# Performance work log

Measured on AMD Instinct MI355X. Metric: run time of the kernel, lower is better.

Reference implementation:

```python
"""Hybrid decoder trunk: DEPTH layers of a Hymba-style parallel-head-group block.

Each layer is macaron-style:
  x += 0.5 * g0 * SwiGLU(adaRMSNorm0(x))
  x += g1 * W_out[ concat( DilatedAttn(h1), ShortGatedConv(h1) ) ],  h1 = adaRMSNorm1(x)
  x += 0.5 * g2 * SwiGLU(adaRMSNorm2(x))
where adaRMSNorm_i(x) = RMSNorm(x) * (1 + scale_i(c)) + shift_i(c) and (shift, scale, gate)
come from a per-layer linear map of silu(c).
One combined input projection feeds both mixers: q|k|v for the attention head group and
B|C|u for the short-conv channel group.
Dilated attention (LongNet mixture of dilations, causal, NoPE, QK-norm): every attention
head evaluates three branches (window, dilation) in {(128,1),(512,4),(2048,16)}; query t
attends to t, t-d, t-2d, ... down to t-window (keys gathered by stride via a residue-class
reshape, then a banded 128-block sliding window). Branch outputs are combined with weights
proportional to their softmax denominators.
Short conv: y = B * conv3(C * u), causal depthwise width-3 convolution over positions.

Inputs:  x (BATCH, SEQ, D_MODEL), c (BATCH, D_MODEL), stacked per-layer weights.
Output:  (BATCH, SEQ, D_MODEL).
"""
import jax, jax.numpy as jnp
from jax import lax

D_MODEL = 1024
BATCH = 4
SEQ = 8192
DEPTH = 2

ATTN_WIDTH = D_MODEL // 2
HEAD_DIM = 64
N_ATTN_HEADS = ATTN_WIDTH // HEAD_DIM
CONV_WIDTH = D_MODEL - ATTN_WIDTH
CONV_K = 3
DILATED_BRANCHES = ((128, 1), (512, 4), (2048, 16))
BLOCK = 128
D_FF = 2816
N_SUB = 3
N_MOD = 3
IN_COLS = 3 * ATTN_WIDTH + 3 * CONV_WIDTH
EPS = 1e-6
NEG = -1e30


def _rmsnorm(x, g):
    xf = x.astype(jnp.float32)
    y = xf * lax.rsqrt(jnp.mean(xf * xf, axis=-1, keepdims=True) + EPS)
    return (y * g.astype(jnp.float32)).astype(x.dtype)


def _band_attention(q, k, v, span):
    """Causal sliding window over a (strided) sequence: query i sees keys i-span..i.
    q, k, v: (N, L, H, hd), L a multiple of BLOCK, span <= BLOCK.
    Returns normalised output (N, L, H, hd) and log softmax denominator (N, L, H) in f32."""
    n, L, h, hd = q.shape
    nb = L // BLOCK
    qb = q.reshape(n, nb, BLOCK, h, hd)
    kb = k.reshape(n, nb, BLOCK, h, hd)
    vb = v.reshape(n, nb, BLOCK, h, hd)
    zk = jnp.zeros_like(kb[:, :1])
    k2 = jnp.concatenate([jnp.concatenate([zk, kb[:, :-1]], axis=1), kb], axis=2)
    v2 = jnp.concatenate([jnp.concatenate([zk, vb[:, :-1]], axis=1), vb], axis=2)
    s = jnp.einsum('nbqhd,nbkhd->nbhqk', qb, k2).astype(jnp.float32) * (hd ** -0.5)
    qi = jnp.arange(BLOCK)[:, None] + BLOCK
    kj = jnp.arange(2 * BLOCK)[None, :]
    dist = qi - kj
    band = (dist >= 0) & (dist <= span)
    blk = jnp.arange(nb)[:, None, None]
    mask = band[None] & ((blk > 0) | (kj[None] >= BLOCK))
    s = jnp.where(mask[None, :, None], s, NEG)
    m = jnp.max(s, axis=-1, keepdims=True)
    p = jnp.exp(s - m)
    l = jnp.sum(p, axis=-1, keepdims=True)
    o = jnp.einsum('nbhqk,nbkhd->nbqhd', (p / l).astype(v.dtype), v2)
    lse = (m + jnp.log(l))[..., 0]
    return o.reshape(n, L, h, hd), lse.transpose(0, 1, 3, 2).reshape(n, L, h)


def _dilated_branch(q, k, v, window, dilation):
    """Query t attends to t - j*dilation, j = 0..window/dilation. Keys gathered by stride:
    positions t = m*dilation + r are regrouped by residue r, giving a dense sliding window
    on each strided subsequence."""
    b, s, h, hd = q.shape
    L = s // dilation
    Lp = -(-L // BLOCK) * BLOCK

    def to_res(t):
        t = t.reshape(b, L, dilation, h, hd).transpose(0, 2, 1, 3, 4).reshape(b * dilation, L, h, hd)
        return jnp.pad(t, ((0, 0), (0, Lp - L), (0, 0), (0, 0)))

    o, lse = _band_attention(to_res(q), to_res(k), to_res(v), window // dilation)
    o = o[:, :L].reshape(b, dilation, L, h, hd).transpose(0, 2, 1, 3, 4).reshape(b, s, h, hd)
    lse = lse[:, :L].reshape(b, dilation, L, h).transpose(0, 2, 1, 3).reshape(b, s, h)
    return o, lse


def _dilated_attention(q, k, v):
    outs, lses = [], []
    for window, dilation in DILATED_BRANCHES:
        o, lse = _dilated_branch(q, k, v, window, dilation)
        outs.append(o)
        lses.append(lse)
    wts = jax.nn.softmax(jnp.stack(lses, axis=-1), axis=-1)
    return jnp.einsum('bshr,rbshd->bshd', wts.astype(q.dtype), jnp.stack(outs, axis=0))


def _short_conv(u, w, bias):
    """Causal depthwise conv, width CONV_K: y[t] = sum_k w[k] u[t-CONV_K+1+k]."""
    y = lax.conv_general_dilated(
        u, w[:, None, :].astype(u.dtype), window_strides=(1,),
        padding=((CONV_K - 1, 0),), dimension_numbers=('NWC', 'WIO', 'NWC'),
        feature_group_count=u.shape[-1])
    return y + bias


def _swiglu(h, w1, w2):
    g, up = jnp.split(h @ w1, 2, axis=-1)
    return (jax.nn.silu(g) * up) @ w2


def _mixer(h, w_in, q_g, k_g, conv_w, conv_b, w_out):
    b, s, _ = h.shape
    A, C = ATTN_WIDTH, CONV_WIDTH
    proj = h @ w_in
    q, k, v, gb, gc, u = jnp.split(proj, [A, 2 * A, 3 * A, 3 * A + C, 3 * A + 2 * C], axis=-1)
    q = _rmsnorm(q.reshape(b, s, N_ATTN_HEADS, HEAD_DIM), q_g)
    k = _rmsnorm(k.reshape(b, s, N_ATTN_HEADS, HEAD_DIM), k_g)
    v = v.reshape(b, s, N_ATTN_HEADS, HEAD_DIM)
    y_attn = _dilated_attention(q, k, v).reshape(b, s, A)
    y_conv = gb * _short_conv(gc * u, conv_w, conv_b)
    return jnp.concatenate([y_attn, y_conv], axis=-1) @ w_out


def setup_inputs(seed: int = 0) -> dict:
    key = jax.random.key(seed)
    ks = jax.random.split(key, 14)
    D = D_MODEL
    nrm = jax.random.normal
    return {
        "x": nrm(ks[0], (BATCH, SEQ, D), jnp.float32),
        "c": nrm(ks[1], (BATCH, D), jnp.float32),
        "w_ada": nrm(ks[2], (DEPTH, D, N_SUB * N_MOD * D), jnp.float32) * (0.5 * D ** -0.5),
        "b_ada": nrm(ks[3], (DEPTH, N_SUB * N_MOD * D), jnp.float32) * 0.02,
        "norm_g": 1.0 + 0.02 * nrm(ks[4], (DEPTH, N_SUB, D), jnp.float32),
        "w_in": nrm(ks[5], (DEPTH, D, IN_COLS), jnp.float32) * D ** -0.5,
        "q_norm_g": 1.0 + 0.02 * nrm(ks[6], (DEPTH, HEAD_DIM), jnp.float32),
        "k_norm_g": 1.0 + 0.02 * nrm(ks[7], (DEPTH, HEAD_DIM), jnp.float32),
        "conv_w": nrm(ks[8], (DEPTH, CONV_K, CONV_WIDTH), jnp.float32) * CONV_K ** -0.5,
        "conv_b": nrm(ks[9], (DEPTH, CONV_WIDTH), jnp.float32) * 0.02,
        "w_out": nrm(ks[10], (DEPTH, D, D), jnp.float32) * D ** -0.5,
        "ffn_w1": nrm(ks[11], (DEPTH, 2, D, 2 * D_FF), jnp.float32) * D ** -0.5,
        "ffn_w2": nrm(ks[12], (DEPTH, 2, D_FF, D), jnp.float32) * D_FF ** -0.5,
    }


def reference(x, c, w_ada, b_ada, norm_g, w_in, q_norm_g, k_norm_g, conv_w, conv_b,
              w_out, ffn_w1, ffn_w2):
    b = x.shape[0]
    for layer in range(DEPTH):
        mod = (jax.nn.silu(c) @ w_ada[layer] + b_ada[layer]).reshape(b, N_SUB, N_MOD, D_MODEL)
        shift = mod[:, :, 0, None, :]
        scale = mod[:, :, 1, None, :]
        gate = mod[:, :, 2, None, :]

        def ada(z, i):
            return _rmsnorm(z, norm_g[layer, i]) * (1.0 + scale[:, i]) + shift[:, i]

        x = x + 0.5 * gate[:, 0] * _swiglu(ada(x, 0), ffn_w1[layer, 0], ffn_w2[layer, 0])
        x = x + gate[:, 1] * _mixer(ada(x, 1), w_in[layer], q_norm_g[layer], k_norm_g[layer],
                                    conv_w[layer], conv_b[layer], w_out[layer])
        x = x + 0.5 * gate[:, 2] * _swiglu(ada(x, 2), ffn_w1[layer, 1], ffn_w2[layer, 1])
    return x
```

## Files before the change

### kernel.hip

```cpp
#include <hip/hip_runtime.h>
#include <hip/hip_cooperative_groups.h>
#include <cstdio>
#include <cstdint>
namespace cg = cooperative_groups;
namespace pg8 {
#define PG8_LAS __attribute__((address_space(3)))
typedef unsigned short bf16_t;
typedef short bf16x8 __attribute__((ext_vector_type(8)));
typedef float f32x4 __attribute__((ext_vector_type(4)));
typedef unsigned u32x4 __attribute__((ext_vector_type(4)));
constexpr int BM = 256, BK = 64, HALF = 128, HTB = HALF * BK * 2  , STAGE_BYTES = 8 * HTB, NXCD = 8, WGM = 8;

__host__ __device__ __forceinline__ int lds_byte(int r, int c) { const int st = (r >> 4) * 2 + (c >> 5), rr = r & 15, cc = c & 31, ob = rr * 64 + cc * 2; return st * 1024 + (ob ^ (((ob >> 9) & 1) << 5)); }
__host__ __device__ __forceinline__ void stage_rc(int b, int& R, int& C) { const int st = b / 1024, sb = b % 1024, swz = sb ^ (((sb >> 9) & 1) << 5); R = (st >> 1) * 16 + swz / 64; C = (st & 1) * 32 + (swz % 64) / 2; }
__host__ __device__ __forceinline__ int perm32(int rho) { const int n = rho >> 4, i = rho & 15; return 8 * (i >> 2) + 4 * n + (i & 3); }

struct Unit { int pm, pn; };
struct Gemm { const bf16_t* A; const bf16_t* Bt; int M, N, K; };

struct StaticOrder {
    int nM, nN, nwg, G, c;
    __host__ __device__ void init(int M, int N, int G_, int c_) { nM = M / BM; nN = N / BM; nwg = nM * nN; G = G_; c = c_; }
    __host__ __device__ bool next(int i, Unit& u) const {
        const long L = (long)i * G + c; if (L >= nwg) return false;
        int wgid = (int)L; { const int q = nwg / NXCD, r = nwg % NXCD, xcd = wgid % NXCD, off = wgid / NXCD; wgid = (xcd < r ? xcd * (q + 1) : r * (q + 1) + (xcd - r) * q) + off; }
        const int nig = WGM * nN, gid = wgid / nig, fm = gid * WGM, gsz = (nM - fm) < WGM ? (nM - fm) : WGM;
        u.pm = fm + ((wgid % nig) % gsz); u.pn = (wgid % nig) / gsz; return true;
    }
    __device__ __forceinline__ void a_ready(const Unit&) const {}
    __device__ __forceinline__ void done(const Unit&) const {}
};

typedef unsigned u32x2 __attribute__((ext_vector_type(2)));
__device__ __forceinline__ unsigned cvt_pk_bf16(float lo, float hi) { typedef float f2 __attribute__((ext_vector_type(2))); typedef __bf16 b2 __attribute__((ext_vector_type(2)));
    f2 v = {lo, hi}; b2 b = __builtin_convertvector(v, b2); return __builtin_bit_cast(unsigned, b); }
__device__ __forceinline__ float silu_f(float g) { return g * __builtin_amdgcn_rcpf(1.0f + __builtin_amdgcn_exp2f(-1.4426950408889634f * g)); }

struct EpiSwiglu {
    static constexpr bool PERM = true, AFTER_DRAIN = false;
    bf16_t* O; int ldc;
    __device__ __forceinline__ void operator()(const f32x4 (&acc)[2][2][4][2], const Unit& u, int wr, int wc, int fr, int fq) const {
        const int row0 = u.pm * BM + wr * 64 + fr, col0 = u.pn * HALF + wc * 32 + 8 * fq;
#pragma unroll
        for (int ai = 0; ai < 2; ++ai)
#pragma unroll
            for (int m = 0; m < 4; ++m) {
                const f32x4 g0 = acc[ai][0][m][0], g1 = acc[ai][0][m][1], u0 = acc[ai][1][m][0], u1 = acc[ai][1][m][1];
                u32x4 w;
                w.x = cvt_pk_bf16(silu_f(g0[0]) * u0[0], silu_f(g0[1]) * u0[1]); w.y = cvt_pk_bf16(silu_f(g0[2]) * u0[2], silu_f(g0[3]) * u0[3]);
                w.z = cvt_pk_bf16(silu_f(g1[0]) * u1[0], silu_f(g1[1]) * u1[1]); w.w = cvt_pk_bf16(silu_f(g1[2]) * u1[2], silu_f(g1[3]) * u1[3]);
                *(u32x4*)(O + (size_t)(row0 + ai * HALF + m * 16) * ldc + col0) = w;
            }
    }
};
struct EpiWin {
    static constexpr bool PERM = true, AFTER_DRAIN = false;
    bf16_t* O; int ldc; bf16_t* QKV; const float* qg; const float* kg; float qscale;
    __device__ __forceinline__ void operator()(const f32x4 (&acc)[2][2][4][2], const Unit& u, int wr, int wc, int fr, int fq) const {
        const int row0 = u.pm * BM + wr * 64 + fr, col0 = u.pn * BM + wc * 64 + 8 * fq;
        const int kind = u.pn < 2 ? 1 : (u.pn < 4 ? 2 : 0);
        f32x4 gv[2][2];
#pragma unroll
        for (int bj = 0; bj < 2; ++bj)
#pragma unroll
            for (int n = 0; n < 2; ++n) gv[bj][n] = kind ? *(const f32x4*)((kind == 1 ? qg : kg) + 32 * bj + 8 * fq + 4 * n) : (f32x4){1.f, 1.f, 1.f, 1.f};
        const float ks = kind == 1 ? qscale : 1.0f;
#pragma unroll
        for (int ai = 0; ai < 2; ++ai)
#pragma unroll
            for (int m = 0; m < 4; ++m) {
                float rs = 1.0f;
                if (kind) {
                    float ss = 0.f;
#pragma unroll
                    for (int bj = 0; bj < 2; ++bj)
#pragma unroll
                        for (int n = 0; n < 2; ++n) { const f32x4 x = acc[ai][bj][m][n]; ss += (x[0] * x[0] + x[1] * x[1]) + (x[2] * x[2] + x[3] * x[3]); }
                    ss += __shfl_xor(ss, 16); ss += __shfl_xor(ss, 32);
                    rs = ks * __builtin_amdgcn_rsqf(ss * (1.0f / 64.0f) + 1e-6f);
                }
                const int row = row0 + ai * HALF + m * 16;
                bf16_t* rowp = u.pn < 6 ? QKV + ((size_t)(((u.pn >> 1) * 4 + (row >> 13)) * 8 + (u.pn & 1) * 4 + wc) * 8192 + (row & 8191)) * 64 + 8 * fq
                                        : O + (size_t)row * ldc + (col0 - 1536);
#pragma unroll
                for (int bj = 0; bj < 2; ++bj) {
                    const f32x4 v0 = acc[ai][bj][m][0] * (gv[bj][0] * rs), v1 = acc[ai][bj][m][1] * (gv[bj][1] * rs);
                    u32x4 w; w.x = cvt_pk_bf16(v0[0], v0[1]); w.y = cvt_pk_bf16(v0[2], v0[3]); w.z = cvt_pk_bf16(v1[0], v1[1]); w.w = cvt_pk_bf16(v1[2], v1[3]);
                    *(u32x4*)(rowp + 32 * bj) = w;
                }
            }
    }
};
struct EpiResid {
    static constexpr bool PERM = false, AFTER_DRAIN = false;
    const float* xin; float* out; const float* gate; int gate_bstride; int rows_per_batch_shift; float gs;
    __device__ __forceinline__ void operator()(const f32x4 (&acc)[2][2][4][2], const Unit& u, int wr, int wc, int fr, int fq) const {
        const int b = (u.pm * BM) >> rows_per_batch_shift;
        const float* gp = gate + (size_t)b * gate_bstride;
        const int row0 = u.pm * BM + wr * 64 + fr, col0 = u.pn * BM + wc * 32 + 4 * fq;
        f32x4 gv[2][2];
#pragma unroll
        for (int bj = 0; bj < 2; ++bj)
#pragma unroll
            for (int n = 0; n < 2; ++n) gv[bj][n] = *(const f32x4*)(gp + col0 + bj * HALF + n * 16) * gs;
#pragma unroll
        for (int ai = 0; ai < 2; ++ai)
#pragma unroll
            for (int m = 0; m < 4; ++m) { const size_t off = (size_t)(row0 + ai * HALF + m * 16) * 1024 + col0;
#pragma unroll
                for (int bj = 0; bj < 2; ++bj)
#pragma unroll
                    for (int n = 0; n < 2; ++n) { const f32x4 xv = *(const f32x4*)(xin + off + bj * HALF + n * 16); *(f32x4*)(out + off + bj * HALF + n * 16) = xv + gv[bj][n] * acc[ai][bj][m][n]; } }
    }
};
template <class Epi, class Sched, bool ALIGN_EPI = false, bool SP2 = false>
__device__ __forceinline__ void gemm_phase(PG8_LAS unsigned char* lds, const int tid, const Gemm g, const Sched& S, const Epi& E) {
    const int wid = __builtin_amdgcn_readfirstlane(tid >> 6), lane = tid & 63, wr = wid >> 2, wc = wid & 3, fr = lane & 15, fq = lane >> 4;
    const int K = g.K, nt = K / BK;
    unsigned voffA[2], voffB[2];
#pragma unroll
    for (int i = 0; i < 2; ++i) { int R, C; stage_rc(tid * 16 + i * 8192, R, C); const int Rb = Epi::PERM ? ((R & ~31) + perm32(R & 31)) : R;
        voffA[i] = (unsigned)(R * K + C) * 2u; voffB[i] = (unsigned)(Rb * K + C) * 2u; }
    const size_t kstep = (size_t)(BK * 2);
    const size_t hstep = (size_t)HALF * K * 2;
    const size_t tstep = 2 * hstep;
    const unsigned ldsw = (unsigned)wid * 1024u;
    const int aoff = lds_byte(wr * 64 + fr, fq * 8), boff = lds_byte(wc * 32 + fr, fq * 8);
#define PG8_SA(b, h) (((b) * 2 + (h)) * HTB)
#define PG8_SB(b, h) ((4 + (b) * 2 + (h)) * HTB)
#define PG8_STAGE(bufoff, gbase, voff) do { _Pragma("unroll") for (int _i = 0; _i < 2; ++_i) \
        __builtin_amdgcn_global_load_lds((const unsigned*)((const char*)(gbase) + (voff)[_i]), (PG8_LAS unsigned*)(lds + (bufoff) + ldsw + _i * 8192), 16, 0, 0); } while (0)
#define PG8_LDA(dst, b, h) do { _Pragma("unroll") for (int m = 0; m < 4; ++m) _Pragma("unroll") for (int k = 0; k < 2; ++k) dst[m][k] = *(const PG8_LAS bf16x8*)(lds + PG8_SA(b, h) + aoff + m * 2048 + k * 1024); } while (0)
#define PG8_LDB(dst, b, h) do { _Pragma("unroll") for (int n = 0; n < 2; ++n) _Pragma("unroll") for (int k = 0; k < 2; ++k) dst[n][k] = *(const PG8_LAS bf16x8*)(lds + PG8_SB(b, h) + boff + n * 2048 + k * 1024); } while (0)
#define PG8_MMA(ai, bj, At, Bt) do { __builtin_amdgcn_s_setprio(1); _Pragma("unroll") for (int m = 0; m < 4; ++m) _Pragma("unroll") for (int n = 0; n < 2; ++n) _Pragma("unroll") for (int k = 0; k < 2; ++k) \
        acc[ai][bj][m][n] = __builtin_amdgcn_mfma_f32_16x16x32_bf16(Bt[n][k], At[m][k], acc[ai][bj][m][n], 0, 0, 0); __builtin_amdgcn_s_setprio(0); } while (0)
// ... 103 lines not shown
typedef float f32x4 __attribute__((ext_vector_type(4)));
typedef float f32x16 __attribute__((ext_vector_type(16)));
typedef unsigned u32x4 __attribute__((ext_vector_type(4)));
typedef unsigned u32x2 __attribute__((ext_vector_type(2)));
constexpr int DM = 1024, NB = 4, SEQ = 8192, DEPTH = 2, FF = 2816, NH = 8, HD = 64, AW = 512, INC = 3072, MODW = 9216;
constexpr int M = NB * SEQ;
constexpr float EPS = 1e-6f;
constexpr float QSCALE = 0.125f * 1.4426950408889634f;
constexpr float NEGBIG = -1e30f;
constexpr int NWAVES = 8, NTHR = 512;
constexpr size_t MiB = 1u << 20;
constexpr size_t WS_MOD = 0;
constexpr size_t WS_W = 2 * MiB;
constexpr size_t W1_BYTES = (size_t)2 * FF * DM * 2, W2_BYTES = (size_t)DM * FF * 2, WIN_BYTES = (size_t)INC * DM * 2, WOUT_BYTES = (size_t)DM * DM * 2;
constexpr size_t LW_W1 = 0, LW_W2 = 2 * W1_BYTES, LW_WIN = LW_W2 + 2 * W2_BYTES, LW_WOUT = LW_WIN + WIN_BYTES, LW_BYTES = LW_WOUT + WOUT_BYTES;
static_assert(WS_W + DEPTH * LW_BYTES <= 88 * MiB, "weights");
constexpr size_t WS_H = 88 * MiB;
constexpr size_t WS_YC = 152 * MiB;
constexpr size_t WS_ACT = 216 * MiB;
constexpr size_t WS_QKV = WS_ACT + 96 * MiB;
constexpr size_t WS_O23 = 408 * MiB;
constexpr size_t WS_LSE = 472 * MiB;
constexpr size_t WS_CTL = 474 * MiB, CTL_BYTES = 16384;
constexpr size_t WS_END = 475 * MiB;
constexpr int RING_BYTES = 131072, WSCR_OFF = RING_BYTES, MISC_OFF = RING_BYTES + NWAVES * 512, LDS_BYTES = MISC_OFF + 256;

__device__ __forceinline__ float bf_lo(unsigned u) { return __uint_as_float(u << 16); }
__device__ __forceinline__ float bf_hi(unsigned u) { return __uint_as_float(u & 0xffff0000u); }
__device__ __forceinline__ float wave_sum(float v) {
#pragma unroll
    for (int o = 1; o < 64; o <<= 1) v += __shfl_xor(v, o);
    return v;
}
using pg8::cvt_pk_bf16;

__device__ __forceinline__ void transpose_item(const float* W, int K, int N, bf16_t* WT, int k0, int src_n0, int dst_n0, LAS float* scr, int lane) {
#pragma unroll 8
    for (int i = 0; i < 32; ++i) { const int kk = 2 * i + (lane >> 5); scr[kk * 33 + (lane & 31)] = W[(size_t)(k0 + kk) * N + src_n0 + (lane & 31)]; }
    asm volatile("s_waitcnt lgkmcnt(0)" ::: "memory");
    const int c = lane & 7;
#pragma unroll
    for (int j = 0; j < 4; ++j) { const int n = (lane >> 3) + 8 * j; const LAS float* s = scr + (8 * c) * 33 + n;
        u32x4 o; o.x = cvt_pk_bf16(s[0 * 33], s[1 * 33]); o.y = cvt_pk_bf16(s[2 * 33], s[3 * 33]); o.z = cvt_pk_bf16(s[4 * 33], s[5 * 33]); o.w = cvt_pk_bf16(s[6 * 33], s[7 * 33]);
        *(u32x4*)(WT + (size_t)(dst_n0 + n) * K + k0 + 8 * c) = o; }
    asm volatile("s_waitcnt lgkmcnt(0)" ::: "memory");
}
struct In { const float *x, *c, *w_ada, *b_ada, *norm_g, *w_in, *q_g, *k_g, *conv_w, *conv_b, *w_out, *w1, *w2; };

__device__ __forceinline__ void prologue(const In& I, unsigned char* ws, LAS unsigned char* lds, int tid, int lane, int wave) {
    LAS float* sc = (LAS float*)(lds + 69632);
    LAS float* red = (LAS float*)(lds + 69632 + 16384);
    float* mod = (float*)(ws + WS_MOD);
    for (int i = tid; i < NB * DM; i += NTHR) { const float v = I.c[i]; sc[i] = v / (1.0f + __expf(-v)); }
    __syncthreads();
    for (int it = blockIdx.x; it < DEPTH * (MODW / 64); it += gridDim.x) {
        const int l = it / (MODW / 64), j0 = (it % (MODW / 64)) * 64;
        const float* wp = I.w_ada + (size_t)l * DM * MODW + j0 + lane;
        float a0 = 0.f, a1 = 0.f, a2 = 0.f, a3 = 0.f; const int k0 = wave * 128;
#pragma unroll 8
        for (int k = k0; k < k0 + 128; ++k) { const float w = wp[(size_t)k * MODW]; a0 += sc[k] * w; a1 += sc[DM + k] * w; a2 += sc[2 * DM + k] * w; a3 += sc[3 * DM + k] * w; }
        red[(wave * 4 + 0) * 64 + lane] = a0; red[(wave * 4 + 1) * 64 + lane] = a1; red[(wave * 4 + 2) * 64 + lane] = a2; red[(wave * 4 + 3) * 64 + lane] = a3;
        __syncthreads();
        if (tid < 256) { const int b = tid >> 6, cl = tid & 63; float s = 0.f;
#pragma unroll
            for (int w = 0; w < 8; ++w) s += red[(w * 4 + b) * 64 + cl];
            mod[(size_t)(l * NB + b) * MODW + j0 + cl] = s + I.b_ada[(size_t)l * MODW + j0 + cl]; }
        __syncthreads();
    }
    LAS float* scr = (LAS float*)(lds + wave * 8448);
    const int gw = blockIdx.x * NWAVES + wave, NGW = gridDim.x * NWAVES;
    constexpr int I_W1 = (DM / 64) * (2 * FF / 32), I_W2 = (FF / 64) * (DM / 32), I_WIN = (DM / 64) * (INC / 32), I_WOUT = (DM / 64) * (DM / 32);
    constexpr int I_LAYER = 2 * I_W1 + 2 * I_W2 + I_WIN + I_WOUT;
    for (int it = gw; it < DEPTH * I_LAYER; it += NGW) {
        const int l = it / I_LAYER; int r = it % I_LAYER;
        unsigned char* lw = ws + WS_W + (size_t)l * LW_BYTES;
        if (r < 2 * I_W1) { const int f = r / I_W1; r %= I_W1; const int nblk = 2 * FF / 32, kb = r / nblk, nb = r % nblk, n0 = nb * 32;
            const int pn = n0 >> 8, bj = (n0 >> 7) & 1, i = n0 & 127;
            transpose_item(I.w1 + (size_t)(l * 2 + f) * DM * 2 * FF, DM, 2 * FF, (bf16_t*)(lw + LW_W1 + f * W1_BYTES), kb * 64, bj * FF + 128 * pn + i, n0, scr, lane); continue; }
        r -= 2 * I_W1;
        if (r < 2 * I_W2) { const int f = r / I_W2; r %= I_W2; const int nblk = DM / 32, kb = r / nblk, nb = r % nblk;
            transpose_item(I.w2 + (size_t)(l * 2 + f) * FF * DM, FF, DM, (bf16_t*)(lw + LW_W2 + f * W2_BYTES), kb * 64, nb * 32, nb * 32, scr, lane); continue; }
        r -= 2 * I_W2;
        if (r < I_WIN) { const int nblk = INC / 32, kb = r / nblk, nb = r % nblk, n0 = nb * 32; const int pn = n0 >> 8, bj = (n0 >> 7) & 1, wc = (n0 >> 5) & 3;
            transpose_item(I.w_in + (size_t)l * DM * INC, DM, INC, (bf16_t*)(lw + LW_WIN), kb * 64, 256 * pn + 64 * wc + 32 * bj, n0, scr, lane); continue; }
        r -= I_WIN;
        { const int nblk = DM / 32, kb = r / nblk, nb = r % nblk;
            transpose_item(I.w_out + (size_t)l * DM * DM, DM, DM, (bf16_t*)(lw + LW_WOUT), kb * 64, nb * 32, nb * 32, scr, lane); }
    }
}

__device__ __forceinline__ void norm_phase(const float* xin, bf16_t* h, const float* g, const float* modp  , int lane, int wave) {
    const int gw = blockIdx.x * NWAVES + wave, NGW = gridDim.x * NWAVES;
    for (int chunk = gw; chunk < M / 16; chunk += NGW) {
        const int row0 = chunk * 16, b = row0 >> 13;
        const float* mp = modp + (size_t)b * MODW;
        f32x4 G[4], S[4];
#pragma unroll
        for (int j = 0; j < 4; ++j) { const int c = 4 * lane + 256 * j; G[j] = *(const f32x4*)(g + c) * (*(const f32x4*)(mp + DM + c) + 1.0f); S[j] = *(const f32x4*)(mp + c); }
        for (int r = 0; r < 16; ++r) {
            const f32x4* xr = (const f32x4*)(xin + (size_t)(row0 + r) * DM) + lane;
            f32x4 v[4]; float s = 0.f;
#pragma unroll
            for (int j = 0; j < 4; ++j) { v[j] = xr[64 * j]; s += (v[j].x * v[j].x + v[j].y * v[j].y) + (v[j].z * v[j].z + v[j].w * v[j].w); }
            const float rstd = 1.0f / sqrtf(wave_sum(s) * (1.0f / DM) + EPS);
            u32x2* o8 = (u32x2*)(h + (size_t)(row0 + r) * DM) + lane;
#pragma unroll
            for (int j = 0; j < 4; ++j) { const f32x4 o = v[j] * rstd * G[j] + S[j]; u32x2 w; w.x = cvt_pk_bf16(o.x, o.y); w.y = cvt_pk_bf16(o.z, o.w); o8[64 * j] = w; }
        }
    }
}

__device__ __forceinline__ int crow(int i, int hi) { return (i & 3) + 8 * (i >> 2) + 4 * hi; }
typedef short v4i16_t __attribute__((ext_vector_type(4)));
__device__ __forceinline__ s16x4 vtr(LAS const unsigned char* p) { return __builtin_bit_cast(s16x4, __builtin_amdgcn_ds_read_tr16_b64_v4i16((LAS v4i16_t*)p)); }

struct AttnItem { int dil, b, h, r, nb, br; };
template <bool FINAL> __device__ __forceinline__ AttnItem attn_decode(int R, int wid) {
    AttnItem t; const int it = 2 * R + (wid >> 2);
    if (!FINAL) { const int br = it >> 11, rem = it & 2047, bh = rem >> 6, rn = rem & 63; t.br = br; t.dil = br ? 16 : 4; const int nbc = 64 / t.dil; t.r = rn / nbc; t.nb = rn % nbc; t.b = bh >> 3; t.h = bh & 7; }
    else { const int bh = it >> 6; t.br = 0; t.dil = 1; t.r = 0; t.nb = it & 63; t.b = bh >> 3; t.h = bh & 7; }
    return t;
}
__device__ __forceinline__ void attn_load(const bf16_t* proj, const AttnItem& t, u32x4 (&kv)[8], u32x4 (&vv)[8], int tid) {
    const int th = tid & 255;
    const bf16_t* kb = proj + (size_t)((NB + t.b) * NH + t.h) * SEQ * HD;
#pragma unroll
    for (int c = 0; c < 8; ++c) { const int idx = th + 256 * c, j = idx >> 3, ch = idx & 7; const int sidx = (t.nb - 1) * 128 + j;
        if (sidx >= 0) { const bf16_t* p = kb + ((size_t)sidx * t.dil + t.r) * HD + ch * 8; kv[c] = *(const u32x4*)p; vv[c] = *(const u32x4*)(p + (size_t)NB * NH * SEQ * HD); }
        else { kv[c] = (u32x4){0u, 0u, 0u, 0u}; vv[c] = (u32x4){0u, 0u, 0u, 0u}; } }
}
// ... 198 lines not shown
        const unsigned gen = old / nloc;
        if (old + 1u == (gen + 1u) * nloc) {
            __builtin_amdgcn_fence(__ATOMIC_RELEASE, "agent");
            asm volatile("s_waitcnt vmcnt(0)" ::: "memory");
            const unsigned og = xb_add(&bar[XB_TOP], 1u);
            const unsigned tg = og / nx;
            if (og + 1u == (tg + 1u) * nx) xb_add(&bar[XB_TOPGEN], 1u);
            else XB_SPIN(xb_ld(&bar[XB_TOPGEN]) == tg, bar);
            __builtin_amdgcn_fence(__ATOMIC_ACQUIRE, "agent");
            xb_add(&bar[XB_XGEN(b.x)], 1u);
            asm volatile("s_waitcnt vmcnt(0)" ::: "memory");
        } else {
            XB_SPIN(xb_ld(&bar[XB_XGEN(b.x)]) == gen, bar);
            __builtin_amdgcn_fence(__ATOMIC_ACQUIRE, "agent");
            asm volatile("s_waitcnt vmcnt(0)" ::: "memory");
        }
    }
    __syncthreads();
}

#ifndef MK_MULTI
#define MK_MULTI 0
#endif
constexpr int N_PHASES = 1 + 11 * DEPTH;
#ifndef PROBE_DUP_MASK
#define PROBE_DUP_MASK 0
#endif
struct Args { In in; float* out; unsigned char* ws; int ph_lo, ph_hi; };
static_assert(sizeof(Args) == 15 * 8 + 8, "Args has no padding");

__global__ void __launch_bounds__(NTHR, 2) fwd_megakernel(Args a) {
    extern __shared__ __attribute__((aligned(16))) unsigned char lds_raw[];
    LAS unsigned char* lds = (LAS unsigned char*)lds_raw;
    cg::grid_group grid = cg::this_grid();
    const int wave0 = __builtin_amdgcn_readfirstlane(threadIdx.x >> 6);
    unsigned char* ws = a.ws;
    volatile LAS unsigned* MISC = (volatile LAS unsigned*)(lds + MISC_OFF);
    if (threadIdx.x < 16) MISC[threadIdx.x] = 0u;
    __syncthreads();
    XcdBarrier bar; bar.bar = (unsigned*)(ws + WS_CTL); bar.x = 0; bar.st = nullptr;
    if (a.ph_hi - a.ph_lo > 1) bar = xcd_barrier_post((unsigned*)(ws + WS_CTL), MISC + 8);
    float* mod = (float*)(ws + WS_MOD);
    bf16_t* Hb = (bf16_t*)(ws + WS_H); bf16_t* YC = (bf16_t*)(ws + WS_YC); bf16_t* ACT = (bf16_t*)(ws + WS_ACT);
    bf16_t* QKVb = (bf16_t*)(ws + WS_QKV);
    bf16_t* O23 = (bf16_t*)(ws + WS_O23); float* LSE = (float*)(ws + WS_LSE);
    for (int ph_ = a.ph_lo; ph_ < a.ph_hi; ++ph_) {
        int ph = ph_; asm volatile("" : "+s"(ph));
        int nrep = ((PROBE_DUP_MASK >> (ph == 0 ? 11 : (ph - 1) % 11)) & 1) + 1; asm volatile("" : "+s"(nrep));
        for (int rep = 0; rep < nrep; ++rep) {
        asm volatile("" : "+s"(ph));
        int wave = wave0; asm volatile("" : "+s"(wave));
        int lane = (int)__builtin_amdgcn_mbcnt_hi(~0u, __builtin_amdgcn_mbcnt_lo(~0u, 0u)); asm volatile("" : "+v"(lane));
        const int tid = wave * 64 + lane;
        if (ph == 0) { prologue(a.in, ws, lds, tid, lane, wave); }
        else {
            const int q = ph - 1, L = q / 11, k = q % 11;
            unsigned char* lw = ws + WS_W + (size_t)L * LW_BYTES;
            const float* lmod = mod + (size_t)L * NB * MODW;
            const float* xcur = (L == 0 && k <= 2) ? a.in.x : a.out;
            if (k == 0 || k == 3 || k == 8) {
                const int sub = k == 0 ? 0 : (k == 3 ? 1 : 2);
                norm_phase(xcur, Hb, a.in.norm_g + (size_t)(L * 3 + sub) * DM, lmod + sub * 3 * DM, lane, wave);
            } else if (k == 1 || k == 9) {
                const int f = k == 9;
                pg8::Gemm g{Hb, (const bf16_t*)(lw + LW_W1 + f * W1_BYTES), M, 2 * FF, DM}; pg8::StaticOrder S; S.init(M, 2 * FF, gridDim.x, blockIdx.x);
                pg8::EpiSwiglu E{ACT, FF};
                pg8::gemm_phase<pg8::EpiSwiglu, pg8::StaticOrder, true, true>(lds, tid, g, S, E);
            } else if (k == 2 || k == 10 || k == 7) {
                const int f = k == 10, sub = k == 2 ? 0 : (k == 7 ? 1 : 2);
                const bf16_t* A = k == 7 ? YC : ACT; const bf16_t* Bt = k == 7 ? (const bf16_t*)(lw + LW_WOUT) : (const bf16_t*)(lw + LW_W2 + f * W2_BYTES);
                pg8::Gemm g{A, Bt, M, DM, k == 7 ? DM : FF}; pg8::StaticOrder S; S.init(M, DM, gridDim.x, blockIdx.x);
                pg8::EpiResid E{xcur, a.out, lmod + sub * 3 * DM + 2 * DM, MODW, 13, k == 7 ? 1.0f : 0.5f};
                pg8::gemm_phase<pg8::EpiResid, pg8::StaticOrder, true, true>(lds, tid, g, S, E);
            } else if (k == 4) {
                pg8::Gemm g{Hb, (const bf16_t*)(lw + LW_WIN), M, INC, DM}; pg8::StaticOrder S; S.init(M, INC, gridDim.x, blockIdx.x);
                pg8::EpiWin E{ACT, 1536, QKVb, a.in.q_g + L * HD, a.in.k_g + L * HD, QSCALE};
                pg8::gemm_phase<pg8::EpiWin, pg8::StaticOrder, true, true>(lds, tid, g, S, E);
            } else if (k == 5) {
                attn_phase<false>(lds, QKVb, O23, LSE, nullptr, tid, lane, wave);
            } else {
                attn_phase<true>(lds, QKVb, O23, LSE, YC, tid, lane, wave);
                conv_phase(ACT, YC, a.in.conv_w + (size_t)L * 3 * AW, a.in.conv_b + (size_t)L * AW, tid);
            }
        }
        __syncthreads(); }
        if (ph_ + 1 < a.ph_hi) { if (ph_ == 0) grid.sync(); else xcd_barrier(bar); }
    }
}

extern "C" void kernel_launch(void* const* d_in, const int* in_sizes, int n_in, void* d_out, int out_size, void* d_ws, size_t ws_size, hipStream_t stream) {
    static int grid_blocks = 0;
    if (grid_blocks == 0) {
        if (n_in != 13 || in_sizes[0] != M * DM || out_size != M * DM || ws_size < WS_END) { fprintf(stderr, "kernel_launch: unexpected shapes (n_in %d, in0 %d, out %d, ws %zu)\n", n_in, n_in > 0 ? in_sizes[0] : -1, out_size, ws_size); grid_blocks = -1; return; }
        int dev = 0, cus = 0, per_cu = 0;
        hipGetDevice(&dev);
        hipDeviceGetAttribute(&cus, hipDeviceAttributeMultiprocessorCount, dev);
        if (hipFuncSetAttribute((const void*)fwd_megakernel, hipFuncAttributeMaxDynamicSharedMemorySize, LDS_BYTES) != hipSuccess) fprintf(stderr, "kernel_launch: hipFuncSetAttribute failed\n");
        if (hipOccupancyMaxActiveBlocksPerMultiprocessor(&per_cu, (const void*)fwd_megakernel, NTHR, LDS_BYTES) != hipSuccess || per_cu < 1) { fprintf(stderr, "kernel_launch: occupancy query says %d\n", per_cu); per_cu = 1; }
        (void)hipGetLastError();
        grid_blocks = cus * per_cu;
    }
    if (grid_blocks < 0) return;
    Args a{};
    const float** ip = (const float**)&a.in;
    for (int i = 0; i < 13; ++i) ip[i] = (const float*)d_in[i];
    a.out = (float*)d_out; a.ws = (unsigned char*)d_ws;
    if (hipMemsetAsync((char*)d_ws + WS_CTL, 0, CTL_BYTES, stream) != hipSuccess) { fprintf(stderr, "kernel_launch: memset failed\n"); return; }
#if MK_MULTI
    for (int ph = 0; ph < N_PHASES; ++ph) { a.ph_lo = ph; a.ph_hi = ph + 1; hipLaunchKernelGGL(fwd_megakernel, dim3(grid_blocks), dim3(NTHR), LDS_BYTES, stream, a); }
#else
    a.ph_lo = 0; a.ph_hi = N_PHASES;
    void* args[] = {&a};
    hipError_t e = hipLaunchCooperativeKernel((const void*)fwd_megakernel, dim3(grid_blocks), dim3(NTHR), args, LDS_BYTES, stream);
    if (e != hipSuccess) fprintf(stderr, "cooperative launch failed: %s (grid %d)\n", hipGetErrorString(e), grid_blocks);
#endif
}
```

Before: 3.342 ms.

## Fuse adaRMSNorm into residual-GEMM epilogues and fold shift into weight bias

Removes the three standalone norm phases per layer. The residual epilogue now writes x*g*(1+scale) as bf16 and atomically accumulates per-row sums of squares. The consuming GEMM epilogues apply rsqrt(rss) and add a per-batch bias shift@W, precomputed during weight transposition. This cuts grid barriers and a full read/write pass of activations per norm. In exchange the epilogues do extra work, use atomics, carry a larger zeroed workspace, and change rounding (the norm is applied after the bf16 GEMM).

```diff
diff --git a/kernel.hip b/kernel.hip
--- a/kernel.hip
+++ b/kernel.hip
@@ -39,13 +39,21 @@
 struct EpiSwiglu {
     static constexpr bool PERM = true, AFTER_DRAIN = false;
     bf16_t* O; int ldc;
+    const float* rss; const float* sw;
     __device__ __forceinline__ void operator()(const f32x4 (&acc)[2][2][4][2], const Unit& u, int wr, int wc, int fr, int fq) const {
         const int row0 = u.pm * BM + wr * 64 + fr, col0 = u.pn * HALF + wc * 32 + 8 * fq;
+        const float* swp = sw + (size_t)((u.pm * BM) >> 13) * (2 * 2816) + u.pn * BM + wc * 32 + 8 * fq;
+        f32x4 sv[2][2];
+#pragma unroll
+        for (int bj = 0; bj < 2; ++bj)
+#pragma unroll
+            for (int n = 0; n < 2; ++n) sv[bj][n] = *(const f32x4*)(swp + bj * HALF + 4 * n);
 #pragma unroll
         for (int ai = 0; ai < 2; ++ai)
 #pragma unroll
             for (int m = 0; m < 4; ++m) {
-                const f32x4 g0 = acc[ai][0][m][0], g1 = acc[ai][0][m][1], u0 = acc[ai][1][m][0], u1 = acc[ai][1][m][1];
+                const float rs = __builtin_amdgcn_rsqf(rss[row0 + ai * HALF + m * 16] * (1.0f / 1024.0f) + 1e-6f);
+                const f32x4 g0 = acc[ai][0][m][0] * rs + sv[0][0], g1 = acc[ai][0][m][1] * rs + sv[0][1], u0 = acc[ai][1][m][0] * rs + sv[1][0], u1 = acc[ai][1][m][1] * rs + sv[1][1];
                 u32x4 w;
                 w.x = cvt_pk_bf16(silu_f(g0[0]) * u0[0], silu_f(g0[1]) * u0[1]); w.y = cvt_pk_bf16(silu_f(g0[2]) * u0[2], silu_f(g0[3]) * u0[3]);
                 w.z = cvt_pk_bf16(silu_f(g1[0]) * u1[0], silu_f(g1[1]) * u1[1]); w.w = cvt_pk_bf16(silu_f(g1[2]) * u1[2], silu_f(g1[3]) * u1[3]);
@@ -55,7 +63,7 @@
 };
 struct EpiWin {
     static constexpr bool PERM = true, AFTER_DRAIN = false;
-    bf16_t* O; int ldc; bf16_t* QKV; const float* qg; const float* kg; float qscale;
+    bf16_t* O; int ldc; bf16_t* QKV; const float* qg; const float* kg; float qscale; const float* rss; const float* sw;
     __device__ __forceinline__ void operator()(const f32x4 (&acc)[2][2][4][2], const Unit& u, int wr, int wc, int fr, int fq) const {
         const int row0 = u.pm * BM + wr * 64 + fr, col0 = u.pn * BM + wc * 64 + 8 * fq;
         const int kind = u.pn < 2 ? 1 : (u.pn < 4 ? 2 : 0);
@@ -65,17 +73,29 @@
 #pragma unroll
             for (int n = 0; n < 2; ++n) gv[bj][n] = kind ? *(const f32x4*)((kind == 1 ? qg : kg) + 32 * bj + 8 * fq + 4 * n) : (f32x4){1.f, 1.f, 1.f, 1.f};
         const float ks = kind == 1 ? qscale : 1.0f;
+        const float* swp = sw + (size_t)((u.pm * BM) >> 13) * (2 * 2816) + u.pn * BM + wc * 32 + 8 * fq;
+        f32x4 sv[2][2];
+#pragma unroll
+        for (int bj = 0; bj < 2; ++bj)
+#pragma unroll
+            for (int n = 0; n < 2; ++n) sv[bj][n] = *(const f32x4*)(swp + bj * HALF + 4 * n);
 #pragma unroll
         for (int ai = 0; ai < 2; ++ai)
 #pragma unroll
             for (int m = 0; m < 4; ++m) {
+                const float rn = __builtin_amdgcn_rsqf(rss[row0 + ai * HALF + m * 16] * (1.0f / 1024.0f) + 1e-6f);
+                f32x4 hv[2][2];
+#pragma unroll
+                for (int bj = 0; bj < 2; ++bj)
+#pragma unroll
+                    for (int n = 0; n < 2; ++n) hv[bj][n] = acc[ai][bj][m][n] * rn + sv[bj][n];
                 float rs = 1.0f;
                 if (kind) {
                     float ss = 0.f;
 #pragma unroll
                     for (int bj = 0; bj < 2; ++bj)
 #pragma unroll
-                        for (int n = 0; n < 2; ++n) { const f32x4 x = acc[ai][bj][m][n]; ss += (x[0] * x[0] + x[1] * x[1]) + (x[2] * x[2] + x[3] * x[3]); }
+                        for (int n = 0; n < 2; ++n) { const f32x4 x = hv[bj][n]; ss += (x[0] * x[0] + x[1] * x[1]) + (x[2] * x[2] + x[3] * x[3]); }
                     ss += __shfl_xor(ss, 16); ss += __shfl_xor(ss, 32);
                     rs = ks * __builtin_amdgcn_rsqf(ss * (1.0f / 64.0f) + 1e-6f);
                 }
@@ -84,7 +104,7 @@
                                         : O + (size_t)row * ldc + (col0 - 1536);
 #pragma unroll
                 for (int bj = 0; bj < 2; ++bj) {
-                    const f32x4 v0 = acc[ai][bj][m][0] * (gv[bj][0] * rs), v1 = acc[ai][bj][m][1] * (gv[bj][1] * rs);
+                    const f32x4 v0 = hv[bj][0] * (gv[bj][0] * rs), v1 = hv[bj][1] * (gv[bj][1] * rs);
                     u32x4 w; w.x = cvt_pk_bf16(v0[0], v0[1]); w.y = cvt_pk_bf16(v0[2], v0[3]); w.z = cvt_pk_bf16(v1[0], v1[1]); w.w = cvt_pk_bf16(v1[2], v1[3]);
                     *(u32x4*)(rowp + 32 * bj) = w;
                 }
@@ -93,24 +113,33 @@
 };
 struct EpiResid {
     static constexpr bool PERM = false, AFTER_DRAIN = false;
-    const float* xin; float* out; const float* gate; int gate_bstride; int rows_per_batch_shift; float gs;
+    struct P { const float* xin; float* out; const float* gate; bf16_t* xg; float* rss; const float* ng; const float* nmod; float gs; int has; };
+    const PG8_LAS P* pp;
     __device__ __forceinline__ void operator()(const f32x4 (&acc)[2][2][4][2], const Unit& u, int wr, int wc, int fr, int fq) const {
-        const int b = (u.pm * BM) >> rows_per_batch_shift;
-        const float* gp = gate + (size_t)b * gate_bstride;
+        const float* xin = pp->xin; float* out = pp->out; const float* gate = pp->gate; bf16_t* xg = pp->xg; float* rss = pp->rss; const float* ng = pp->ng; const float* nmod = pp->nmod;
+        const float gs = pp->gs; const int has = pp->has;
+        const int b = (u.pm * BM) >> 13;
+        const float* gp = gate + (size_t)b * 9216;
         const int row0 = u.pm * BM + wr * 64 + fr, col0 = u.pn * BM + wc * 32 + 4 * fq;
-        f32x4 gv[2][2];
+        f32x4 gv[2][2], Gn[2][2];
 #pragma unroll
         for (int bj = 0; bj < 2; ++bj)
 #pragma unroll
-            for (int n = 0; n < 2; ++n) gv[bj][n] = *(const f32x4*)(gp + col0 + bj * HALF + n * 16) * gs;
+            for (int n = 0; n < 2; ++n) { gv[bj][n] = *(const f32x4*)(gp + col0 + bj * HALF + n * 16) * gs;
+                Gn[bj][n] = *(const f32x4*)(ng + col0 + bj * HALF + n * 16) * (*(const f32x4*)(nmod + (size_t)b * 9216 + 1024 + col0 + bj * HALF + n * 16) + 1.0f); }
 #pragma unroll
         for (int ai = 0; ai < 2; ++ai)
 #pragma unroll
-            for (int m = 0; m < 4; ++m) { const size_t off = (size_t)(row0 + ai * HALF + m * 16) * 1024 + col0;
+            for (int m = 0; m < 4; ++m) { const int row = row0 + ai * HALF + m * 16; const size_t off = (size_t)row * 1024 + col0; float ss = 0.f;
 #pragma unroll
                 for (int bj = 0; bj < 2; ++bj)
 #pragma unroll
-                    for (int n = 0; n < 2; ++n) { const f32x4 xv = *(const f32x4*)(xin + off + bj * HALF + n * 16); *(f32x4*)(out + off + bj * HALF + n * 16) = xv + gv[bj][n] * acc[ai][bj][m][n]; } }
+                    for (int n = 0; n < 2; ++n) { const f32x4 xv = *(const f32x4*)(xin + off + bj * HALF + n * 16); const f32x4 o = xv + gv[bj][n] * acc[ai][bj][m][n];
+                        *(f32x4*)(out + off + bj * HALF + n * 16) = o;
+                        if (has) { const f32x4 y = o * Gn[bj][n]; u32x2 w; w.x = cvt_pk_bf16(y[0], y[1]); w.y = cvt_pk_bf16(y[2], y[3]); *(u32x2*)(xg + off + bj * HALF + n * 16) = w;
+                            ss += (o[0] * o[0] + o[1] * o[1]) + (o[2] * o[2] + o[3] * o[3]); } }
+                if (has) { ss += __shfl_xor(ss, 16); ss += __shfl_xor(ss, 32);
+                    if (fq == 0) __hip_atomic_fetch_add(rss + row, ss, __ATOMIC_RELAXED, __HIP_MEMORY_SCOPE_AGENT); } }
     }
 };
 template <class Epi, class Sched, bool ALIGN_EPI = false, bool SP2 = false>
@@ -260,7 +289,13 @@
 constexpr size_t WS_O23 = 408 * MiB;
 constexpr size_t WS_LSE = 472 * MiB;
 constexpr size_t WS_CTL = 474 * MiB, CTL_BYTES = 16384;
-constexpr size_t WS_END = 475 * MiB;
+constexpr int NSW = 2 * FF;
+constexpr size_t WS_SW = WS_CTL + CTL_BYTES, SW_BYTES = (size_t)DEPTH * 3 * NB * NSW * 4;
+constexpr size_t WS_RSS = WS_SW + SW_BYTES, RSS_BYTES = (size_t)DEPTH * 3 * M * 4;
+constexpr size_t ZERO_BYTES = CTL_BYTES + SW_BYTES + RSS_BYTES;
+constexpr size_t WS_ST = 476 * MiB;
+static_assert(WS_CTL + ZERO_BYTES <= WS_ST, "zeroed region");
+constexpr size_t WS_END = 477 * MiB;
 constexpr int RING_BYTES = 131072, WSCR_OFF = RING_BYTES, MISC_OFF = RING_BYTES + NWAVES * 512, LDS_BYTES = MISC_OFF + 256;
 
 __device__ __forceinline__ float bf_lo(unsigned u) { return __uint_as_float(u << 16); }
@@ -272,23 +307,12 @@
 }
 using pg8::cvt_pk_bf16;
 
-__device__ __forceinline__ void transpose_item(const float* W, int K, int N, bf16_t* WT, int k0, int src_n0, int dst_n0, LAS float* scr, int lane) {
-#pragma unroll 8
-    for (int i = 0; i < 32; ++i) { const int kk = 2 * i + (lane >> 5); scr[kk * 33 + (lane & 31)] = W[(size_t)(k0 + kk) * N + src_n0 + (lane & 31)]; }
-    asm volatile("s_waitcnt lgkmcnt(0)" ::: "memory");
-    const int c = lane & 7;
-#pragma unroll
-    for (int j = 0; j < 4; ++j) { const int n = (lane >> 3) + 8 * j; const LAS float* s = scr + (8 * c) * 33 + n;
-        u32x4 o; o.x = cvt_pk_bf16(s[0 * 33], s[1 * 33]); o.y = cvt_pk_bf16(s[2 * 33], s[3 * 33]); o.z = cvt_pk_bf16(s[4 * 33], s[5 * 33]); o.w = cvt_pk_bf16(s[6 * 33], s[7 * 33]);
-        *(u32x4*)(WT + (size_t)(dst_n0 + n) * K + k0 + 8 * c) = o; }
-    asm volatile("s_waitcnt lgkmcnt(0)" ::: "memory");
-}
 struct In { const float *x, *c, *w_ada, *b_ada, *norm_g, *w_in, *q_g, *k_g, *conv_w, *conv_b, *w_out, *w1, *w2; };
 
-__device__ __forceinline__ void prologue(const In& I, unsigned char* ws, LAS unsigned char* lds, int tid, int lane, int wave) {
+__device__ __forceinline__ void mod_phase(const In& I, unsigned char* ws, LAS unsigned char* lds, int tid, int lane, int wave) {
     LAS float* sc = (LAS float*)(lds + 69632);
     LAS float* red = (LAS float*)(lds + 69632 + 16384);
-    float* mod = (float*)(ws + WS_MOD);
+    float* mod = (float*)(ws + WS_MOD); float* ST = (float*)(ws + WS_ST);
     for (int i = tid; i < NB * DM; i += NTHR) { const float v = I.c[i]; sc[i] = v / (1.0f + __expf(-v)); }
     __syncthreads();
     for (int it = blockIdx.x; it < DEPTH * (MODW / 64); it += gridDim.x) {
@@ -302,48 +326,72 @@
         if (tid < 256) { const int b = tid >> 6, cl = tid & 63; float s = 0.f;
 #pragma unroll
             for (int w = 0; w < 8; ++w) s += red[(w * 4 + b) * 64 + cl];
-            mod[(size_t)(l * NB + b) * MODW + j0 + cl] = s + I.b_ada[(size_t)l * MODW + j0 + cl]; }
+            const int j = j0 + cl; const float v = s + I.b_ada[(size_t)l * MODW + j];
+            mod[(size_t)(l * NB + b) * MODW + j] = v;
+            const int sub = j / 3072, jj = j % 3072; if (jj < DM) ST[((size_t)(l * 3 + sub) * DM + jj) * NB + b] = v; }
         __syncthreads();
     }
+}
+__device__ __forceinline__ void transpose_item(const float* W, int K, int N, bf16_t* WT, int k0, int src_n0, int dst_n0, LAS float* scr, int lane, const float* st, float* sw) {
+#pragma unroll 8
+    for (int i = 0; i < 32; ++i) { const int kk = 2 * i + (lane >> 5); scr[kk * 33 + (lane & 31)] = W[(size_t)(k0 + kk) * N + src_n0 + (lane & 31)]; }
+    asm volatile("s_waitcnt lgkmcnt(0)" ::: "memory");
+    const int c = lane & 7;
+#pragma unroll
+    for (int j = 0; j < 4; ++j) { const int n = (lane >> 3) + 8 * j; const LAS float* s = scr + (8 * c) * 33 + n;
+        u32x4 o; o.x = cvt_pk_bf16(s[0 * 33], s[1 * 33]); o.y = cvt_pk_bf16(s[2 * 33], s[3 * 33]); o.z = cvt_pk_bf16(s[4 * 33], s[5 * 33]); o.w = cvt_pk_bf16(s[6 * 33], s[7 * 33]);
+        *(u32x4*)(WT + (size_t)(dst_n0 + n) * K + k0 + 8 * c) = o; }
+    if (st) { const int n = lane & 31, hf = lane >> 5; f32x4 a4 = {0.f, 0.f, 0.f, 0.f};
+#pragma unroll 8
+        for (int i = 0; i < 32; ++i) { const int kk = hf * 32 + i; a4 += *(const f32x4*)(st + (size_t)(k0 + kk) * NB) * scr[kk * 33 + n]; }
+#pragma unroll
+        for (int b = 0; b < 4; ++b) a4[b] += __shfl_xor(a4[b], 32);
+        if (hf == 0) {
+#pragma unroll
+            for (int b = 0; b < 4; ++b) __hip_atomic_fetch_add(sw + (size_t)b * NSW + dst_n0 + n, a4[b], __ATOMIC_RELAXED, __HIP_MEMORY_SCOPE_AGENT); } }
+    asm volatile("s_waitcnt lgkmcnt(0)" ::: "memory");
+}
+__device__ __forceinline__ void weights_phase(const In& I, unsigned char* ws, LAS unsigned char* lds, int tid, int lane, int wave) {
     LAS float* scr = (LAS float*)(lds + wave * 8448);
     const int gw = blockIdx.x * NWAVES + wave, NGW = gridDim.x * NWAVES;
+    const float* ST = (const float*)(ws + WS_ST); float* SW = (float*)(ws + WS_SW);
     constexpr int I_W1 = (DM / 64) * (2 * FF / 32), I_W2 = (FF / 64) * (DM / 32), I_WIN = (DM / 64) * (INC / 32), I_WOUT = (DM / 64) * (DM / 32);
     constexpr int I_LAYER = 2 * I_W1 + 2 * I_W2 + I_WIN + I_WOUT;
     for (int it = gw; it < DEPTH * I_LAYER; it += NGW) {
         const int l = it / I_LAYER; int r = it % I_LAYER;
         unsigned char* lw = ws + WS_W + (size_t)l * LW_BYTES;
         if (r < 2 * I_W1) { const int f = r / I_W1; r %= I_W1; const int nblk = 2 * FF / 32, kb = r / nblk, nb = r % nblk, n0 = nb * 32;
-            const int pn = n0 >> 8, bj = (n0 >> 7) & 1, i = n0 & 127;
-            transpose_item(I.w1 + (size_t)(l * 2 + f) * DM * 2 * FF, DM, 2 * FF, (bf16_t*)(lw + LW_W1 + f * W1_BYTES), kb * 64, bj * FF + 128 * pn + i, n0, scr, lane); continue; }
+            const int pn = n0 >> 8, bj = (n0 >> 7) & 1, i = n0 & 127, sub = 2 * f;
+            transpose_item(I.w1 + (size_t)(l * 2 + f) * DM * 2 * FF, DM, 2 * FF, (bf16_t*)(lw + LW_W1 + f * W1_BYTES), kb * 64, bj * FF + 128 * pn + i, n0, scr, lane,
+                           ST + (size_t)(l * 3 + sub) * DM * NB, SW + (size_t)(l * 3 + sub) * NB * NSW); continue; }
         r -= 2 * I_W1;
         if (r < 2 * I_W2) { const int f = r / I_W2; r %= I_W2; const int nblk = DM / 32, kb = r / nblk, nb = r % nblk;
-            transpose_item(I.w2 + (size_t)(l * 2 + f) * FF * DM, FF, DM, (bf16_t*)(lw + LW_W2 + f * W2_BYTES), kb * 64, nb * 32, nb * 32, scr, lane); continue; }
+            transpose_item(I.w2 + (size_t)(l * 2 + f) * FF * DM, FF, DM, (bf16_t*)(lw + LW_W2 + f * W2_BYTES), kb * 64, nb * 32, nb * 32, scr, lane, nullptr, nullptr); continue; }
         r -= 2 * I_W2;
         if (r < I_WIN) { const int nblk = INC / 32, kb = r / nblk, nb = r % nblk, n0 = nb * 32; const int pn = n0 >> 8, bj = (n0 >> 7) & 1, wc = (n0 >> 5) & 3;
-            transpose_item(I.w_in + (size_t)l * DM * INC, DM, INC, (bf16_t*)(lw + LW_WIN), kb * 64, 256 * pn + 64 * wc + 32 * bj, n0, scr, lane); continue; }
+            transpose_item(I.w_in + (size_t)l * DM * INC, DM, INC, (bf16_t*)(lw + LW_WIN), kb * 64, 256 * pn + 64 * wc + 32 * bj, n0, scr, lane,
+                           ST + (size_t)(l * 3 + 1) * DM * NB, SW + (size_t)(l * 3 + 1) * NB * NSW); continue; }
         r -= I_WIN;
         { const int nblk = DM / 32, kb = r / nblk, nb = r % nblk;
-            transpose_item(I.w_out + (size_t)l * DM * DM, DM, DM, (bf16_t*)(lw + LW_WOUT), kb * 64, nb * 32, nb * 32, scr, lane); }
-    }
-}
-
-__device__ __forceinline__ void norm_phase(const float* xin, bf16_t* h, const float* g, const float* modp  , int lane, int wave) {
-    const int gw = blockIdx.x * NWAVES + wave, NGW = gridDim.x * NWAVES;
+            transpose_item(I.w_out + (size_t)l * DM * DM, DM, DM, (bf16_t*)(lw + LW_WOUT), kb * 64, nb * 32, nb * 32, scr, lane, nullptr, nullptr); }
+    }
+    const float* mod = (const float*)(ws + WS_MOD); bf16_t* XG = (bf16_t*)(ws + WS_H); float* RSS = (float*)(ws + WS_RSS);
     for (int chunk = gw; chunk < M / 16; chunk += NGW) {
         const int row0 = chunk * 16, b = row0 >> 13;
-        const float* mp = modp + (size_t)b * MODW;
-        f32x4 G[4], S[4];
-#pragma unroll
-        for (int j = 0; j < 4; ++j) { const int c = 4 * lane + 256 * j; G[j] = *(const f32x4*)(g + c) * (*(const f32x4*)(mp + DM + c) + 1.0f); S[j] = *(const f32x4*)(mp + c); }
+        const float* mp = mod + (size_t)b * MODW;
+        f32x4 G[4];
+#pragma unroll
+        for (int j = 0; j < 4; ++j) { const int c = 4 * lane + 256 * j; G[j] = *(const f32x4*)(I.norm_g + c) * (*(const f32x4*)(mp + DM + c) + 1.0f); }
         for (int r = 0; r < 16; ++r) {
-            const f32x4* xr = (const f32x4*)(xin + (size_t)(row0 + r) * DM) + lane;
-            f32x4 v[4]; float s = 0.f;
-#pragma unroll
-            for (int j = 0; j < 4; ++j) { v[j] = xr[64 * j]; s += (v[j].x * v[j].x + v[j].y * v[j].y) + (v[j].z * v[j].z + v[j].w * v[j].w); }
-            const float rstd = 1.0f / sqrtf(wave_sum(s) * (1.0f / DM) + EPS);
-            u32x2* o8 = (u32x2*)(h + (size_t)(row0 + r) * DM) + lane;
-#pragma unroll
-            for (int j = 0; j < 4; ++j) { const f32x4 o = v[j] * rstd * G[j] + S[j]; u32x2 w; w.x = cvt_pk_bf16(o.x, o.y); w.y = cvt_pk_bf16(o.z, o.w); o8[64 * j] = w; }
+            const f32x4* xr = (const f32x4*)(I.x + (size_t)(row0 + r) * DM) + lane;
+            f32x4 v[4]; float ssq = 0.f;
+#pragma unroll
+            for (int j = 0; j < 4; ++j) { v[j] = xr[64 * j]; ssq += (v[j].x * v[j].x + v[j].y * v[j].y) + (v[j].z * v[j].z + v[j].w * v[j].w); }
+            ssq = wave_sum(ssq);
+            if (lane == 0) RSS[row0 + r] = ssq;
+            u32x2* o8 = (u32x2*)(XG + (size_t)(row0 + r) * DM) + lane;
+#pragma unroll
+            for (int j = 0; j < 4; ++j) { const f32x4 o = v[j] * G[j]; u32x2 w; w.x = cvt_pk_bf16(o.x, o.y); w.y = cvt_pk_bf16(o.z, o.w); o8[64 * j] = w; }
         }
     }
 }
@@ -588,12 +636,17 @@
 #ifndef MK_MULTI
 #define MK_MULTI 0
 #endif
-constexpr int N_PHASES = 1 + 11 * DEPTH;
+constexpr int N_PHASES = 2 + 8 * DEPTH;
 #ifndef PROBE_DUP_MASK
 #define PROBE_DUP_MASK 0
 #endif
 struct Args { In in; float* out; unsigned char* ws; int ph_lo, ph_hi; };
 static_assert(sizeof(Args) == 15 * 8 + 8, "Args has no padding");
+template <class T> __device__ __forceinline__ T* uptr(T* p) {
+    const unsigned long long v = (unsigned long long)p;
+    const unsigned lo = __builtin_amdgcn_readfirstlane((unsigned)v), hi = __builtin_amdgcn_readfirstlane((unsigned)(v >> 32));
+    return (T*)(((unsigned long long)hi << 32) | lo);
+}
 
 __global__ void __launch_bounds__(NTHR, 2) fwd_megakernel(Args a) {
     extern __shared__ __attribute__((aligned(16))) unsigned char lds_raw[];
@@ -607,42 +660,47 @@
     XcdBarrier bar; bar.bar = (unsigned*)(ws + WS_CTL); bar.x = 0; bar.st = nullptr;
     if (a.ph_hi - a.ph_lo > 1) bar = xcd_barrier_post((unsigned*)(ws + WS_CTL), MISC + 8);
     float* mod = (float*)(ws + WS_MOD);
-    bf16_t* Hb = (bf16_t*)(ws + WS_H); bf16_t* YC = (bf16_t*)(ws + WS_YC); bf16_t* ACT = (bf16_t*)(ws + WS_ACT);
+    bf16_t* XG = (bf16_t*)(ws + WS_H); bf16_t* YC = (bf16_t*)(ws + WS_YC); bf16_t* ACT = (bf16_t*)(ws + WS_ACT);
     bf16_t* QKVb = (bf16_t*)(ws + WS_QKV);
     bf16_t* O23 = (bf16_t*)(ws + WS_O23); float* LSE = (float*)(ws + WS_LSE);
+    float* SW = (float*)(ws + WS_SW); float* RSS = (float*)(ws + WS_RSS);
     for (int ph_ = a.ph_lo; ph_ < a.ph_hi; ++ph_) {
         int ph = ph_; asm volatile("" : "+s"(ph));
-        int nrep = ((PROBE_DUP_MASK >> (ph == 0 ? 11 : (ph - 1) % 11)) & 1) + 1; asm volatile("" : "+s"(nrep));
+        int nrep = ph < 2 ? 1 : ((PROBE_DUP_MASK >> ((ph - 2) % 8)) & 1) + 1; asm volatile("" : "+s"(nrep));
         for (int rep = 0; rep < nrep; ++rep) {
         asm volatile("" : "+s"(ph));
         int wave = wave0; asm volatile("" : "+s"(wave));
         int lane = (int)__builtin_amdgcn_mbcnt_hi(~0u, __builtin_amdgcn_mbcnt_lo(~0u, 0u)); asm volatile("" : "+v"(lane));
         const int tid = wave * 64 + lane;
-        if (ph == 0) { prologue(a.in, ws, lds, tid, lane, wave); }
+        if (ph == 0) { mod_phase(a.in, ws, lds, tid, lane, wave); }
+        else if (ph == 1) { weights_phase(a.in, ws, lds, tid, lane, wave); }
         else {
-            const int q = ph - 1, L = q / 11, k = q % 11;
+            const int q = ph - 2, L = q / 8, k = q % 8;
             unsigned char* lw = ws + WS_W + (size_t)L * LW_BYTES;
             const float* lmod = mod + (size_t)L * NB * MODW;
-            const float* xcur = (L == 0 && k <= 2) ? a.in.x : a.out;
-            if (k == 0 || k == 3 || k == 8) {
-                const int sub = k == 0 ? 0 : (k == 3 ? 1 : 2);
-                norm_phase(xcur, Hb, a.in.norm_g + (size_t)(L * 3 + sub) * DM, lmod + sub * 3 * DM, lane, wave);
-            } else if (k == 1 || k == 9) {
-                const int f = k == 9;
-                pg8::Gemm g{Hb, (const bf16_t*)(lw + LW_W1 + f * W1_BYTES), M, 2 * FF, DM}; pg8::StaticOrder S; S.init(M, 2 * FF, gridDim.x, blockIdx.x);
-                pg8::EpiSwiglu E{ACT, FF};
+            if (k == 0 || k == 6) {
+                const int f = k == 6, sub = 2 * f;
+                pg8::Gemm g{XG, (const bf16_t*)(lw + LW_W1 + f * W1_BYTES), M, 2 * FF, DM}; pg8::StaticOrder S; S.init(M, 2 * FF, gridDim.x, blockIdx.x);
+                pg8::EpiSwiglu E{ACT, FF, RSS + (size_t)(L * 3 + sub) * M, SW + (size_t)(L * 3 + sub) * NB * NSW};
                 pg8::gemm_phase<pg8::EpiSwiglu, pg8::StaticOrder, true, true>(lds, tid, g, S, E);
-            } else if (k == 2 || k == 10 || k == 7) {
-                const int f = k == 10, sub = k == 2 ? 0 : (k == 7 ? 1 : 2);
-                const bf16_t* A = k == 7 ? YC : ACT; const bf16_t* Bt = k == 7 ? (const bf16_t*)(lw + LW_WOUT) : (const bf16_t*)(lw + LW_W2 + f * W2_BYTES);
-                pg8::Gemm g{A, Bt, M, DM, k == 7 ? DM : FF}; pg8::StaticOrder S; S.init(M, DM, gridDim.x, blockIdx.x);
-                pg8::EpiResid E{xcur, a.out, lmod + sub * 3 * DM + 2 * DM, MODW, 13, k == 7 ? 1.0f : 0.5f};
+            } else if (k == 1 || k == 7 || k == 5) {
+                const int f = k == 7, sub = k == 1 ? 0 : (k == 5 ? 1 : 2);
+                const float* xcur = (L == 0 && k == 1) ? a.in.x : a.out;
+                const bf16_t* A = k == 5 ? YC : ACT; const bf16_t* Bt = k == 5 ? (const bf16_t*)(lw + LW_WOUT) : (const bf16_t*)(lw + LW_W2 + f * W2_BYTES);
+                pg8::Gemm g{A, Bt, M, DM, k == 5 ? DM : FF}; pg8::StaticOrder S; S.init(M, DM, gridDim.x, blockIdx.x);
+                const int nn = L * 3 + sub + 1;
+                const bool has = nn < DEPTH * 3; const int ni = has ? nn : 0;
+                LAS pg8::EpiResid::P* pp = (LAS pg8::EpiResid::P*)(lds + MISC_OFF + 64);
+                if (tid == 0) { pp->xin = xcur; pp->out = a.out; pp->gate = lmod + sub * 3 * DM + 2 * DM; pp->xg = XG; pp->rss = RSS + (size_t)ni * M; pp->ng = a.in.norm_g + (size_t)ni * DM;
+                    pp->nmod = mod + (size_t)(ni / 3) * NB * MODW + (ni % 3) * 3 * DM; pp->gs = k == 5 ? 1.0f : 0.5f; pp->has = has ? 1 : 0; }
+                __syncthreads();
+                pg8::EpiResid E{pp};
                 pg8::gemm_phase<pg8::EpiResid, pg8::StaticOrder, true, true>(lds, tid, g, S, E);
-            } else if (k == 4) {
-                pg8::Gemm g{Hb, (const bf16_t*)(lw + LW_WIN), M, INC, DM}; pg8::StaticOrder S; S.init(M, INC, gridDim.x, blockIdx.x);
-                pg8::EpiWin E{ACT, 1536, QKVb, a.in.q_g + L * HD, a.in.k_g + L * HD, QSCALE};
+            } else if (k == 2) {
+                pg8::Gemm g{XG, (const bf16_t*)(lw + LW_WIN), M, INC, DM}; pg8::StaticOrder S; S.init(M, INC, gridDim.x, blockIdx.x);
+                pg8::EpiWin E{ACT, 1536, QKVb, a.in.q_g + L * HD, a.in.k_g + L * HD, QSCALE, RSS + (size_t)(L * 3 + 1) * M, SW + (size_t)(L * 3 + 1) * NB * NSW};
                 pg8::gemm_phase<pg8::EpiWin, pg8::StaticOrder, true, true>(lds, tid, g, S, E);
-            } else if (k == 5) {
+            } else if (k == 3) {
                 attn_phase<false>(lds, QKVb, O23, LSE, nullptr, tid, lane, wave);
             } else {
                 attn_phase<true>(lds, QKVb, O23, LSE, YC, tid, lane, wave);
@@ -671,7 +729,7 @@
     const float** ip = (const float**)&a.in;
     for (int i = 0; i < 13; ++i) ip[i] = (const float*)d_in[i];
     a.out = (float*)d_out; a.ws = (unsigned char*)d_ws;
-    if (hipMemsetAsync((char*)d_ws + WS_CTL, 0, CTL_BYTES, stream) != hipSuccess) { fprintf(stderr, "kernel_launch: memset failed\n"); return; }
+    if (hipMemsetAsync((char*)d_ws + WS_CTL, 0, ZERO_BYTES, stream) != hipSuccess) { fprintf(stderr, "kernel_launch: memset failed\n"); return; }
 #if MK_MULTI
     for (int ph = 0; ph < N_PHASES; ++ph) { a.ph_lo = ph; a.ph_hi = ph + 1; hipLaunchKernelGGL(fwd_megakernel, dim3(grid_blocks), dim3(NTHR), LDS_BYTES, stream, a); }
 #else
```

Measured after the change: 3.335 ms. About the same (-0.2%).
